# Performance work log

Hardware: AMD Instinct MI355X
Metric: run time of the kernel (lower is better)

Reference implementation:

```python
import math
import jax, jax.numpy as jnp
from jax import lax

D_MODEL = 1024
BATCH = 2
SEQ = 8192
DEPTH = 1
DEC_BATCH = 8
DEC_SEQ = 4096

HEAD_DIM = 64
SSD_HEADS = 8
SSD_WIDTH = SSD_HEADS * HEAD_DIM
SSD_GROUPS = 2
SSD_STATE = 128
SSD_CONV = 5
SSD_CHUNK = 128
ATT_HEADS = 8
ATT_WIDTH = ATT_HEADS * HEAD_DIM
MIX_WIDTH = SSD_WIDTH + ATT_WIDTH
DILATED_PATTERNS = ((128, 1), (512, 4), (2048, 16))
ROPE_DIMS = HEAD_DIM // 4
ROPE_THETA = 500000.0
MEM_LEN = 256
XATT_HEADS = 4
XATT_HEAD_DIM = D_MODEL // XATT_HEADS
D_FF = 4 * D_MODEL
EPS = 1e-6
NEG_INF = -1e30
CONV_CH = SSD_WIDTH + 2 * SSD_GROUPS * SSD_STATE
OFF_Z = 0
OFF_XBC = OFF_Z + SSD_WIDTH
OFF_DT = OFF_XBC + CONV_CH
OFF_Q = OFF_DT + 2 * SSD_HEADS
OFF_K = OFF_Q + ATT_WIDTH
OFF_V = OFF_K + ATT_WIDTH
IN_COLS = OFF_V + ATT_WIDTH


def rmsnorm(x, g):
    xf = x.astype(jnp.float32)
    y = xf * lax.rsqrt(jnp.mean(xf * xf, axis=-1, keepdims=True) + EPS)
    return (y * g.astype(jnp.float32)).astype(x.dtype)


def rope_partial(t, pos):
    half = ROPE_DIMS // 2
    inv_freq = jnp.power(jnp.float32(ROPE_THETA), -jnp.arange(half, dtype=jnp.float32) / half)
    ang = pos.astype(jnp.float32)[:, None] * inv_freq[None, :]
    cos = jnp.cos(ang)[:, None, :]
    sin = jnp.sin(ang)[:, None, :]
    t1 = t[..., :half]
    t2 = t[..., half:ROPE_DIMS]
    return jnp.concatenate([t1 * cos - t2 * sin, t2 * cos + t1 * sin, t[..., ROPE_DIMS:]], axis=-1)


def centred_depthwise_conv(u, w, b):
    pad = (SSD_CONV - 1) // 2
    out = lax.conv_general_dilated(u, w[:, None, :].astype(u.dtype), window_strides=(1,),
                                   padding=[(pad, pad)], dimension_numbers=('NWC', 'WIO', 'NWC'),
                                   feature_group_count=u.shape[-1])
    return out + b.astype(u.dtype)


def ssd_chunked_scan(x, dt, A, Bm, Cm):
    bsz, l, h, p = x.shape
    g, n = Bm.shape[2], Bm.shape[3]
    r = h // g
    q = SSD_CHUNK
    c = l // q
    x = x.reshape(bsz, c, q, g, r, p)
    dt = dt.reshape(bsz, c, q, g, r)
    Bm = Bm.reshape(bsz, c, q, g, n)
    Cm = Cm.reshape(bsz, c, q, g, n)
    a_cs = jnp.cumsum(dt * A.reshape(g, r), axis=2)
    xdt = x * dt[..., None]
    causal = jnp.tril(jnp.ones((q, q), dtype=bool))[:, :, None, None]
    seg = a_cs[:, :, :, None] - a_cs[:, :, None, :]
    lmat = jnp.where(causal, jnp.exp(jnp.where(causal, seg, 0.0)), 0.0)
    cb = jnp.einsum('bcign,bcjgn->bcijg', Cm, Bm)
    y_diag = jnp.einsum('bcijg,bcijgr,bcjgrp->bcigrp', cb, lmat, xdt)
    decay_to_end = jnp.exp(a_cs[:, :, -1:] - a_cs)
    chunk_states = jnp.einsum('bcjgn,bcjgr,bcjgrp->bcgrpn', Bm, decay_to_end, xdt)
    chunk_decay = jnp.exp(a_cs[:, :, -1])

    def step(carry, inp):
        st, dec = inp
        return carry * dec[..., None, None] + st, carry

    init = jnp.zeros((bsz, g, r, p, n), jnp.float32)
    _, prev = lax.scan(step, init, (jnp.moveaxis(chunk_states, 1, 0), jnp.moveaxis(chunk_decay, 1, 0)))
    prev = jnp.moveaxis(prev, 0, 1)
    y_off = jnp.einsum('bcign,bcgrpn,bcigr->bcigrp', Cm, prev, jnp.exp(a_cs))
    return (y_diag + y_off).reshape(bsz, l, h, p)


def ssd_mixer(u_z, u_xbc, u_dt, conv_w, conv_b, A_log, dt_bias, D, norm_g):
    bsz, s, _ = u_z.shape
    xbc = jax.nn.silu(centred_depthwise_conv(u_xbc, conv_w, conv_b)).astype(jnp.float32)
    xs = xbc[..., :SSD_WIDTH].reshape(bsz, s, SSD_HEADS, HEAD_DIM)
    nbc = SSD_GROUPS * SSD_STATE
    Bm = xbc[..., SSD_WIDTH:SSD_WIDTH + nbc].reshape(bsz, s, SSD_GROUPS, SSD_STATE)
    Cm = xbc[..., SSD_WIDTH + nbc:].reshape(bsz, s, SSD_GROUPS, SSD_STATE)
    dt = jax.nn.softplus(u_dt.astype(jnp.float32).reshape(bsz, s, 2, SSD_HEADS) + dt_bias.astype(jnp.float32))
    A = -jnp.exp(A_log.astype(jnp.float32))
    flip = lambda t: jnp.flip(t, axis=1)
    y_fwd = ssd_chunked_scan(xs, dt[:, :, 0], A[0], Bm, Cm)
    y_bwd = flip(ssd_chunked_scan(flip(xs), flip(dt[:, :, 1]), A[1], flip(Bm), flip(Cm)))
    y = (y_fwd + y_bwd + D.astype(jnp.float32)[:, None] * xs).reshape(bsz, s, SSD_WIDTH)
    y = y * jax.nn.silu(u_z.astype(jnp.float32))
    return rmsnorm(y, norm_g)


def band_pattern(q, k, v, dil, half):
    bsz, s, h, e = q.shape
    L = s // dil
    blk = half
    nb = -(-L // blk)
    Lp = nb * blk

    def to_classes(t, lo, hi):
        t = t.reshape(bsz, L, dil, h, e).transpose(0, 2, 1, 3, 4)
        return jnp.pad(t, ((0, 0), (0, 0), (lo, hi), (0, 0), (0, 0)))

    def windows(t):
        tr = to_classes(t, blk, Lp - L + blk).reshape(bsz, dil, nb + 2, blk, h, e)
        return jnp.concatenate([tr[:, :, :-2], tr[:, :, 1:-1], tr[:, :, 2:]], axis=3)

    qc = to_classes(q, 0, Lp - L).reshape(bsz, dil, nb, blk, h, e)
    kw = windows(k)
    vw = windows(v)
    ii = jnp.arange(blk)[:, None]
    tt = jnp.arange(3 * blk)[None, :]
    delta = tt - blk - ii
    m_k = jnp.arange(nb)[:, None, None] * blk - blk + tt[None]
    valid = (jnp.abs(delta) <= half)[None] & (m_k >= 0) & (m_k < L)
    scores = jnp.einsum('bdnihe,bdnthe->bdnhit', qc, kw) / math.sqrt(e)
    scores = jnp.where(valid[:, None], scores, NEG_INF)
    mx = jnp.max(scores, axis=-1, keepdims=True)
    pr = jnp.exp(scores - mx)
    den = jnp.sum(pr, axis=-1)
    o = jnp.einsum('bdnhit,bdnthe->bdnihe', pr, vw) / jnp.moveaxis(den, 3, 4)[..., None]
    lse = jnp.moveaxis(mx[..., 0] + jnp.log(den), 3, 4)

    def from_classes(t):
        tail = t.shape[4:]
        t = t.reshape(bsz, dil, Lp, *tail)[:, :, :L]
        return jnp.swapaxes(t, 1, 2).reshape(bsz, s, *tail)

    return from_classes(o), from_classes(lse)


def dilated_attention(q, k, v):
    outs = []
    lses = []
    for window, dil in DILATED_PATTERNS:
        o, lse = band_pattern(q, k, v, dil, window // (2 * dil))
        outs.append(o)
        lses.append(lse)
    w = jax.nn.softmax(jnp.stack(lses, axis=0), axis=0)
    return jnp.sum(w[..., None] * jnp.stack(outs, axis=0), axis=0)


def attention_mixer(u_q, u_k, u_v, q_g, k_g, out_g):
    bsz, s, _ = u_q.shape
    pos = jnp.arange(s)
    shp = (bsz, s, ATT_HEADS, HEAD_DIM)
    q = rope_partial(rmsnorm(u_q.reshape(shp).astype(jnp.float32), q_g), pos)
    k = rope_partial(rmsnorm(u_k.reshape(shp).astype(jnp.float32), k_g), pos)
    v = u_v.reshape(shp).astype(jnp.float32)
    o = dilated_attention(q, k, v).reshape(bsz, s, ATT_WIDTH)
    return rmsnorm(o, out_g)


def memory_cross_attention(hn, memn, wq, wkv, q_g, k_g, wo):
    bsz, s, _ = hn.shape
    m = memn.shape[1]
    q = (hn @ wq).reshape(bsz, s, XATT_HEADS, XATT_HEAD_DIM).astype(jnp.float32)
    kv = (memn @ wkv).reshape(bsz, m, 2, XATT_HEADS, XATT_HEAD_DIM).astype(jnp.float32)
    q = rmsnorm(q, q_g)
    k = rmsnorm(kv[:, :, 0], k_g)
    v = kv[:, :, 1]
    sc = jnp.einsum('bshe,bmhe->bhsm', q, k) / math.sqrt(XATT_HEAD_DIM)
    p = jax.nn.softmax(sc, axis=-1)
    o = jnp.einsum('bhsm,bmhe->bshe', p, v).reshape(bsz, s, D_MODEL)
    return o.astype(hn.dtype) @ wo


def encoder_layer(x, mem, p):
    u = rmsnorm(x, p['mix_norm_g']) @ p['w_in']
    ssd_out = ssd_mixer(u[..., OFF_Z:OFF_XBC], u[..., OFF_XBC:OFF_DT], u[..., OFF_DT:OFF_Q],
                        p['conv_w'], p['conv_b'], p['ssd_A_log'], p['ssd_dt_bias'], p['ssd_D'],
                        p['ssd_norm_g'])
    att_out = attention_mixer(u[..., OFF_Q:OFF_K], u[..., OFF_K:OFF_V], u[..., OFF_V:IN_COLS],
                              p['att_q_norm_g'], p['att_k_norm_g'], p['att_out_norm_g'])
    h = x + jnp.concatenate([ssd_out, att_out], axis=-1).astype(x.dtype) @ p['w_out']
    h = h + memory_cross_attention(rmsnorm(h, p['xatt_norm_g']), rmsnorm(mem, p['mem_norm_g']),
                                   p['xatt_wq'], p['xatt_wkv'], p['xatt_q_norm_g'],
                                   p['xatt_k_norm_g'], p['xatt_wo'])
    hm = rmsnorm(h, p['mlp_norm_g'])
    return h + jnp.square(jax.nn.relu(hm @ p['mlp_w1'])) @ p['mlp_w2']


def trunk(x, mem, params):
    for layer in range(DEPTH):
        x = encoder_layer(x, mem, {name: arr[layer] for name, arr in params.items()})
    return x


def setup_inputs(seed: int = 0) -> dict:
    key = jax.random.key(seed)
    ks = jax.random.split(key, 32)
    f32 = jnp.float32
    nrm = lambda k, shape, scale: jax.random.normal(k, shape, f32) * scale
    gain = lambda k, n: 1.0 + 0.02 * jax.random.normal(k, (DEPTH, n), f32)
    dt0 = jnp.exp(jax.random.uniform(ks[8], (DEPTH, 2, SSD_HEADS), f32, math.log(1e-3), math.log(1e-1)))
    return {
        'x_prompt': nrm(ks[0], (BATCH, SEQ, D_MODEL), 1.0),
        'x_sample': nrm(ks[1], (DEC_BATCH, DEC_SEQ, D_MODEL), 1.0),
        'mem_prompt': nrm(ks[2], (BATCH, MEM_LEN, D_MODEL), 1.0),
        'mem_sample': nrm(ks[3], (DEC_BATCH, MEM_LEN, D_MODEL), 1.0),
        'mix_norm_g': gain(ks[4], D_MODEL),
        'w_in': nrm(ks[5], (DEPTH, D_MODEL, IN_COLS), D_MODEL ** -0.5),
        'conv_w': nrm(ks[6], (DEPTH, SSD_CONV, CONV_CH), SSD_CONV ** -0.5),
        'conv_b': nrm(ks[7], (DEPTH, CONV_CH), 0.02),
        'ssd_A_log': jnp.log(jax.random.uniform(ks[9], (DEPTH, 2, SSD_HEADS), f32, 1.0, 16.0)),
        'ssd_dt_bias': dt0 + jnp.log(-jnp.expm1(-dt0)),
        'ssd_D': 1.0 + 0.02 * jax.random.normal(ks[10], (DEPTH, SSD_HEADS), f32),
        'ssd_norm_g': gain(ks[11], SSD_WIDTH),
        'att_q_norm_g': gain(ks[12], HEAD_DIM),
        'att_k_norm_g': gain(ks[13], HEAD_DIM),
        'att_out_norm_g': gain(ks[14], ATT_WIDTH),
        'w_out': nrm(ks[15], (DEPTH, MIX_WIDTH, D_MODEL), MIX_WIDTH ** -0.5),
        'xatt_norm_g': gain(ks[16], D_MODEL),
        'mem_norm_g': gain(ks[17], D_MODEL),
        'xatt_wq': nrm(ks[18], (DEPTH, D_MODEL, D_MODEL), D_MODEL ** -0.5),
        'xatt_wkv': nrm(ks[19], (DEPTH, D_MODEL, 2 * D_MODEL), D_MODEL ** -0.5),
        'xatt_q_norm_g': gain(ks[20], XATT_HEAD_DIM),
        'xatt_k_norm_g': gain(ks[21], XATT_HEAD_DIM),
        'xatt_wo': nrm(ks[22], (DEPTH, D_MODEL, D_MODEL), D_MODEL ** -0.5),
        'mlp_norm_g': gain(ks[23], D_MODEL),
        'mlp_w1': nrm(ks[24], (DEPTH, D_MODEL, D_FF), D_MODEL ** -0.5),
        'mlp_w2': nrm(ks[25], (DEPTH, D_FF, D_MODEL), D_FF ** -0.5),
    }


# ... rest of the reference not shown
```

## Files before the change

### kernel.hip

```cpp
#include <hip/hip_runtime.h>
#include <hip/hip_cooperative_groups.h>
#include <cstdio>
#include <cstdint>
namespace cg = cooperative_groups;
namespace pg8 {
#define PG8_LAS __attribute__((address_space(3)))
typedef unsigned short bf16_t;
typedef short bf16x8 __attribute__((ext_vector_type(8)));
typedef float f32x4 __attribute__((ext_vector_type(4)));
typedef unsigned u32x4 __attribute__((ext_vector_type(4)));
constexpr int BM = 256, BK = 64, HALF = 128, HTB = HALF * BK * 2  , STAGE_BYTES = 8 * HTB, NXCD = 8, WGM = 8;

__host__ __device__ __forceinline__ int lds_byte(int r, int c) { const int st = (r >> 4) * 2 + (c >> 5), rr = r & 15, cc = c & 31, ob = rr * 64 + cc * 2; return st * 1024 + (ob ^ (((ob >> 9) & 1) << 5)); }
__host__ __device__ __forceinline__ void stage_rc(int b, int& R, int& C) { const int st = b / 1024, sb = b % 1024, swz = sb ^ (((sb >> 9) & 1) << 5); R = (st >> 1) * 16 + swz / 64; C = (st & 1) * 32 + (swz % 64) / 2; }
__host__ __device__ __forceinline__ int perm32(int rho) { const int n = rho >> 4, i = rho & 15; return 8 * (i >> 2) + 4 * n + (i & 3); }

struct Unit { int pm, pn; };
struct Gemm { const bf16_t* A; const bf16_t* Bt; int M, N, K; };

struct StaticOrder {
    int nM, nN, nwg, G, c;
    __host__ __device__ void init(int M, int N, int G_, int c_) { nM = M / BM; nN = N / BM; nwg = nM * nN; G = G_; c = c_; }
    __host__ __device__ bool next(int i, Unit& u) const {
        const long L = (long)i * G + c; if (L >= nwg) return false;
// ... 54 lines not shown
        PG8_WAIT_V(6); PG8_BAR;
    } else {
        PG8_STAGE(PG8_SB(0, 0), cB, voffB); PG8_STAGE(PG8_SA(0, 0), cA, voffA); PG8_STAGE(PG8_SB(0, 1), cB + hstep, voffB); PG8_STAGE(PG8_SA(0, 1), cA + hstep, voffA);
        if (wr == 1) PG8_BAR;
        PG8_WAIT_V(4); PG8_BAR;
        PG8_STAGE(PG8_SB(1, 0), cB + kstep, voffB); PG8_STAGE(PG8_SA(1, 0), cA + kstep, voffA); PG8_STAGE(PG8_SB(1, 1), cB + hstep + kstep, voffB);
        PG8_WAIT_V(6); PG8_BAR;
    }
    for (;;) {
        const bool has_next = S.next(ui + 1, nxt);
        const char* nA = has_next ? (const char*)g.A + (size_t)nxt.pm * tstep : cA; const char* nB = has_next ? (const char*)g.Bt + (size_t)nxt.pn * tstep : cB;
        for (int t = 0; t < nt; t += 2) {
            const bool last = (t == nt - 2);
            const char* a1 = cA + (size_t)(t + 1) * kstep;
            const char* a2 = last ? nA : cA + (size_t)(t + 2) * kstep; const char* b2 = last ? nB : cB + (size_t)(t + 2) * kstep;
            const char* a3 = a2 + kstep; const char* b3 = b2 + kstep;
            if (last && has_next) S.a_ready(nxt);
            if constexpr (SP2) {
            PG8_LDB(B0, 0, 0); PG8_LDB(B1, 0, 1); PG8_SCHED; PG8_LDA(At, 0, 0); PG8_STAGE(PG8_SA(1, 1), a1 + hstep, voffA);
            PG8_WAIT_V(8); PG8_WAIT_L(0); PG8_BAR; PG8_MMA(0, 0, At, B0); PG8_MMA(0, 1, At, B1); PG8_BAR; PG8_SCHED;
            PG8_LDA(At, 0, 1); PG8_STAGE(PG8_SB(0, 0), b2, voffB); PG8_STAGE(PG8_SB(0, 1), b2 + hstep, voffB); PG8_STAGE(PG8_SA(0, 0), a2, voffA);
            PG8_WAIT_V(8); PG8_WAIT_L(0); PG8_BAR; PG8_MMA(1, 0, At, B0); PG8_MMA(1, 1, At, B1); PG8_BAR; PG8_SCHED;
            PG8_LDB(B0, 1, 0); PG8_LDB(B1, 1, 1); PG8_SCHED; PG8_LDA(At, 1, 0); PG8_STAGE(PG8_SA(0, 1), a2 + hstep, voffA);
            PG8_WAIT_V(8); PG8_WAIT_L(0); PG8_BAR; PG8_MMA(0, 0, At, B0); PG8_MMA(0, 1, At, B1); PG8_BAR; PG8_SCHED;
            PG8_LDA(At, 1, 1); PG8_STAGE(PG8_SB(1, 0), b3, voffB); PG8_STAGE(PG8_SB(1, 1), b3 + hstep, voffB); PG8_STAGE(PG8_SA(1, 0), a3, voffA);
            PG8_WAIT_V(8); PG8_WAIT_L(0); PG8_BAR; PG8_MMA(1, 0, At, B0); PG8_MMA(1, 1, At, B1); PG8_BAR; PG8_SCHED;
            } else {
            PG8_LDB(B0, 0, 0); PG8_SCHED; PG8_LDA(At, 0, 0); PG8_STAGE(PG8_SA(1, 1), a1 + hstep, voffA);
            PG8_WAIT_L(8); PG8_BAR; PG8_WAIT_L(0); PG8_MMA(0, 0, At, B0); PG8_BAR; PG8_SCHED;
            PG8_LDB(B1, 0, 1); PG8_STAGE(PG8_SB(0, 0), b2, voffB);
            PG8_BAR; PG8_WAIT_L(0); PG8_MMA(0, 1, At, B1); PG8_BAR;
            PG8_LDA(At, 0, 1); PG8_STAGE(PG8_SA(0, 0), a2, voffA);
            PG8_BAR; PG8_WAIT_L(0); PG8_MMA(1, 0, At, B0); PG8_BAR; PG8_SCHED;
            PG8_STAGE(PG8_SB(0, 1), b2 + hstep, voffB);
            PG8_WAIT_V(6); PG8_BAR; PG8_MMA(1, 1, At, B1); PG8_BAR;
            PG8_LDB(B0, 1, 0); PG8_SCHED; PG8_LDA(At, 1, 0); PG8_STAGE(PG8_SA(0, 1), a2 + hstep, voffA);
            PG8_WAIT_L(8); PG8_BAR; PG8_WAIT_L(0); PG8_MMA(0, 0, At, B0); PG8_BAR; PG8_SCHED;
            PG8_LDB(B1, 1, 1); PG8_STAGE(PG8_SB(1, 0), b3, voffB);
            PG8_BAR; PG8_WAIT_L(0); PG8_MMA(0, 1, At, B1); PG8_BAR;
            PG8_LDA(At, 1, 1); PG8_STAGE(PG8_SA(1, 0), a3, voffA);
            PG8_BAR; PG8_WAIT_L(0); PG8_MMA(1, 0, At, B0); PG8_BAR; PG8_SCHED;
            PG8_STAGE(PG8_SB(1, 1), b3 + hstep, voffB);
            PG8_WAIT_V(6); PG8_BAR; PG8_MMA(1, 1, At, B1); PG8_BAR;
            }
        }
        if constexpr (ALIGN_EPI) { if (wr == 0) PG8_BAR; }
        if constexpr (!Epi::AFTER_DRAIN) { E(acc, cur, wr, wc, fr, fq); S.done(cur); }
        if (!has_next) break;
#pragma unroll
        for (int a = 0; a < 2; ++a)
#pragma unroll
            for (int b = 0; b < 2; ++b)
#pragma unroll
                for (int m = 0; m < 4; ++m)
#pragma unroll
                    for (int n = 0; n < 2; ++n) acc[a][b][m][n] = (f32x4){0.f, 0.f, 0.f, 0.f};
        cur = nxt; cA = nA; cB = nB; ++ui;
        if constexpr (ALIGN_EPI) { if (wr == 1) PG8_BAR; }
    }
    PG8_WAIT_V(0);
    if constexpr (!ALIGN_EPI) { if (wr == 0) PG8_BAR; }
    PG8_BAR;
    if constexpr (Epi::AFTER_DRAIN) { E.fused(acc, cur, wr, wc, fr, fq, lds, wid, lane); S.done(cur); }
#undef PG8_SA
#undef PG8_SB
#undef PG8_STAGE
#undef PG8_LDA
#undef PG8_LDB
#undef PG8_MMA
#undef PG8_WAIT_V
#undef PG8_WAIT_L
#undef PG8_BAR
#undef PG8_SCHED
}
}
namespace pg8 {
constexpr int TPROMPT = 16384;
template <int MODE> struct EpiG {
    static constexpr bool PERM = true, AFTER_DRAIN = false;
    bf16_t* ob; int ldb; float* of; const float* r0; const float* r1; float* ssq; const float* rin; size_t split_stride; float* dt; const bf16_t* rb;
    __device__ __forceinline__ void operator()(const f32x4 (&acc)[2][2][4][2], const Unit& u, int wr, int wc, int fr, int fq) const {
        const int row0 = u.pm * BM + wr * 64 + fr; const int colt = u.pn * BM; const int cl = wc * 32 + 8 * fq;
        if (MODE == 2 || MODE == 5 || MODE == 7) {
            f32x4 ca[2][2]; u32x4 cb[2];
            { const int row = row0;
              if (MODE == 2) { const float* rp = (row < TPROMPT ? r0 + (size_t)row * 1024 : r1 + (size_t)(row - TPROMPT) * 1024) + colt + cl;
#pragma unroll
                  for (int bj = 0; bj < 2; ++bj) { ca[bj][0] = *(const f32x4*)(rp + bj * HALF); ca[bj][1] = *(const f32x4*)(rp + bj * HALF + 4); } }
              else { const bf16_t* rp = rb + (size_t)row * 1024 + colt + cl;
#pragma unroll
                  for (int bj = 0; bj < 2; ++bj) cb[bj] = *(const u32x4*)(rp + bj * HALF); } }
#pragma unroll
            for (int g = 0; g < 8; ++g) {
                const int ai = g >> 2, m = g & 3; const int row = row0 + ai * HALF + m * 16;
                f32x4 na[2][2]; u32x4 nb[2];
                if (g < 7) { const int nrow = row0 + ((g + 1) >> 2) * HALF + ((g + 1) & 3) * 16;
                    if (MODE == 2) { const float* rp = (nrow < TPROMPT ? r0 + (size_t)nrow * 1024 : r1 + (size_t)(nrow - TPROMPT) * 1024) + colt + cl;
#pragma unroll
                        for (int bj = 0; bj < 2; ++bj) { na[bj][0] = *(const f32x4*)(rp + bj * HALF); na[bj][1] = *(const f32x4*)(rp + bj * HALF + 4); } }
                    else { const bf16_t* rp = rb + (size_t)nrow * 1024 + colt + cl;
#pragma unroll
                        for (int bj = 0; bj < 2; ++bj) nb[bj] = *(const u32x4*)(rp + bj * HALF); } }
                float s = 0.f;
#pragma unroll
                for (int bj = 0; bj < 2; ++bj) {
                    f32x4 v0 = acc[ai][bj][m][0], v1 = acc[ai][bj][m][1];
                    if (MODE == 2) { v0 += ca[bj][0]; v1 += ca[bj][1]; }
                    else { const u32x4 rr = cb[bj];
                        v0[0] += __uint_as_float(rr.x << 16); v0[1] += __uint_as_float(rr.x & 0xffff0000u); v0[2] += __uint_as_float(rr.y << 16); v0[3] += __uint_as_float(rr.y & 0xffff0000u);
                        v1[0] += __uint_as_float(rr.z << 16); v1[1] += __uint_as_float(rr.z & 0xffff0000u); v1[2] += __uint_as_float(rr.w << 16); v1[3] += __uint_as_float(rr.w & 0xffff0000u); }
                    if (MODE == 7) { float* op = of + (size_t)row * 1024 + colt + cl + bj * HALF; *(f32x4*)op = v0; *(f32x4*)(op + 4) = v1; }
                    else { u32x4 w; w.x = cvt_pk_bf16(v0[0], v0[1]); w.y = cvt_pk_bf16(v0[2], v0[3]); w.z = cvt_pk_bf16(v1[0], v1[1]); w.w = cvt_pk_bf16(v1[2], v1[3]);
                        *(u32x4*)(ob + (size_t)row * 1024 + colt + cl + bj * HALF) = w;
                        s += (v0[0] * v0[0] + v0[1] * v0[1]) + (v0[2] * v0[2] + v0[3] * v0[3]) + (v1[0] * v1[0] + v1[1] * v1[1]) + (v1[2] * v1[2] + v1[3] * v1[3]); }
                }
                if (MODE != 7) { s += __shfl_xor(s, 16); s += __shfl_xor(s, 32); if (fq == 0) unsafeAtomicAdd(ssq + row, s); }
                if (g < 7) {
#pragma unroll
                    for (int bj = 0; bj < 2; ++bj) { if (MODE == 2) { ca[bj][0] = na[bj][0]; ca[bj][1] = na[bj][1]; } else cb[bj] = nb[bj]; } }
            }
            return;
        }
        float rsv[2][4];
        if (MODE == 3 || MODE == 6) {
#pragma unroll
            for (int ai = 0; ai < 2; ++ai)
#pragma unroll
                for (int m = 0; m < 4; ++m) rsv[ai][m] = rin[row0 + ai * HALF + m * 16];
#pragma unroll
            for (int ai = 0; ai < 2; ++ai)
#pragma unroll
                for (int m = 0; m < 4; ++m) rsv[ai][m] = 1.0f / sqrtf(rsv[ai][m] * (1.0f / 1024.0f) + 1e-6f);
        }
#pragma unroll
        for (int ai = 0; ai < 2; ++ai)
#pragma unroll
            for (int m = 0; m < 4; ++m) {
                const int row = row0 + ai * HALF + m * 16;
                if (MODE == 0) {
#pragma unroll
                    for (int bj = 0; bj < 2; ++bj) { const f32x4 v0 = acc[ai][bj][m][0], v1 = acc[ai][bj][m][1]; u32x4 w; w.x = cvt_pk_bf16(v0[0], v0[1]); w.y = cvt_pk_bf16(v0[2], v0[3]); w.z = cvt_pk_bf16(v1[0], v1[1]); w.w = cvt_pk_bf16(v1[2], v1[3]);
                        *(u32x4*)(ob + (size_t)row * ldb + colt + cl + bj * HALF) = w; }
                } else if (MODE == 1) {
                    if (u.pn < 12) { bf16_t* base = ob + (size_t)(u.pn >> 1) * split_stride + (size_t)row * 512 + (u.pn & 1) * 256 + cl;
#pragma unroll
                        for (int bj = 0; bj < 2; ++bj) { const f32x4 v0 = acc[ai][bj][m][0], v1 = acc[ai][bj][m][1]; u32x4 w; w.x = cvt_pk_bf16(v0[0], v0[1]); w.y = cvt_pk_bf16(v0[2], v0[3]); w.z = cvt_pk_bf16(v1[0], v1[1]); w.w = cvt_pk_bf16(v1[2], v1[3]);
                            *(u32x4*)(base + bj * HALF) = w; }
                    } else if (wc == 0 && fq < 2) { float* p = dt + (size_t)row * 16 + 8 * fq; *(f32x4*)p = acc[ai][0][m][0]; *(f32x4*)(p + 4) = acc[ai][0][m][1]; }
                } else if (MODE == 2) {
                    const float* rp = (row < TPROMPT ? r0 + (size_t)row * 1024 : r1 + (size_t)(row - TPROMPT) * 1024) + colt + cl; float s = 0.f;
#pragma unroll
                    for (int bj = 0; bj < 2; ++bj) { const f32x4 v0 = acc[ai][bj][m][0] + *(const f32x4*)(rp + bj * HALF), v1 = acc[ai][bj][m][1] + *(const f32x4*)(rp + bj * HALF + 4);
                        u32x4 w; w.x = cvt_pk_bf16(v0[0], v0[1]); w.y = cvt_pk_bf16(v0[2], v0[3]); w.z = cvt_pk_bf16(v1[0], v1[1]); w.w = cvt_pk_bf16(v1[2], v1[3]);
                        *(u32x4*)(ob + (size_t)row * 1024 + colt + cl + bj * HALF) = w;
                        s += (v0[0] * v0[0] + v0[1] * v0[1]) + (v0[2] * v0[2] + v0[3] * v0[3]) + (v1[0] * v1[0] + v1[1] * v1[1]) + (v1[2] * v1[2] + v1[3] * v1[3]); }
                    s += __shfl_xor(s, 16); s += __shfl_xor(s, 32); if (fq == 0) unsafeAtomicAdd(ssq + row, s);
                } else if (MODE == 5 || MODE == 7) {
                    const bf16_t* rp = rb + (size_t)row * 1024 + colt + cl; float s = 0.f;
#pragma unroll
                    for (int bj = 0; bj < 2; ++bj) { const u32x4 rr = *(const u32x4*)(rp + bj * HALF);
                        f32x4 v0 = acc[ai][bj][m][0], v1 = acc[ai][bj][m][1];
                        v0[0] += __uint_as_float(rr.x << 16); v0[1] += __uint_as_float(rr.x & 0xffff0000u); v0[2] += __uint_as_float(rr.y << 16); v0[3] += __uint_as_float(rr.y & 0xffff0000u);
                        v1[0] += __uint_as_float(rr.z << 16); v1[1] += __uint_as_float(rr.z & 0xffff0000u); v1[2] += __uint_as_float(rr.w << 16); v1[3] += __uint_as_float(rr.w & 0xffff0000u);
                        if (MODE == 5) { u32x4 w; w.x = cvt_pk_bf16(v0[0], v0[1]); w.y = cvt_pk_bf16(v0[2], v0[3]); w.z = cvt_pk_bf16(v1[0], v1[1]); w.w = cvt_pk_bf16(v1[2], v1[3]);
                            *(u32x4*)(ob + (size_t)row * 1024 + colt + cl + bj * HALF) = w;
                            s += (v0[0] * v0[0] + v0[1] * v0[1]) + (v0[2] * v0[2] + v0[3] * v0[3]) + (v1[0] * v1[0] + v1[1] * v1[1]) + (v1[2] * v1[2] + v1[3] * v1[3]); }
                        else { float* op = of + (size_t)row * 1024 + colt + cl + bj * HALF; *(f32x4*)op = v0; *(f32x4*)(op + 4) = v1; } }
                    if (MODE == 5) { s += __shfl_xor(s, 16); s += __shfl_xor(s, 32); if (fq == 0) unsafeAtomicAdd(ssq + row, s); }
                } else if (MODE == 3 || MODE == 6) {
                    const float rs = rsv[ai][m]; float s = 0.f;
#pragma unroll
                    for (int bj = 0; bj < 2; ++bj) { f32x4 v0 = acc[ai][bj][m][0] * rs, v1 = acc[ai][bj][m][1] * rs;
                        if (MODE == 6) {
#pragma unroll
                            for (int e = 0; e < 4; ++e) { const float a = fmaxf(v0[e], 0.f), b = fmaxf(v1[e], 0.f); v0[e] = a * a; v1[e] = b * b; } }
                        u32x4 w; w.x = cvt_pk_bf16(v0[0], v0[1]); w.y = cvt_pk_bf16(v0[2], v0[3]); w.z = cvt_pk_bf16(v1[0], v1[1]); w.w = cvt_pk_bf16(v1[2], v1[3]);
                        *(u32x4*)(ob + (size_t)row * ldb + colt + cl + bj * HALF) = w;
                        if (MODE == 3) s += (v0[0] * v0[0] + v0[1] * v0[1]) + (v0[2] * v0[2] + v0[3] * v0[3]) + (v1[0] * v1[0] + v1[1] * v1[1]) + (v1[2] * v1[2] + v1[3] * v1[3]); }
                    if (MODE == 3) { s += __shfl_xor(s, 16); s += __shfl_xor(s, 32); if (fq == 0) unsafeAtomicAdd(ssq + (size_t)row * 4 + u.pn, s); }
                }
            }
    }
};
}
#define LAS __attribute__((address_space(3)))
typedef unsigned short bf16;
typedef unsigned v4u __attribute__((ext_vector_type(4)));
typedef unsigned v2u __attribute__((ext_vector_type(2)));
typedef float f32x4 __attribute__((ext_vector_type(4)));
typedef short bf16x8 __attribute__((ext_vector_type(8)));
typedef short v4i16_t __attribute__((ext_vector_type(4)));

constexpr int T = 49152, TP = 16384, DM = 1024, NMEM = 2560;
constexpr size_t MiB = 1u << 20;
constexpr size_t SLOT = (size_t)T * 512 * 2;
constexpr size_t OFF_WIN = 384 * MiB, OFF_MEMN = 392 * MiB, OFF_KX = 400 * MiB, OFF_VXT = 408 * MiB, OFF_DT = 416 * MiB, OFF_DEC = 420 * MiB;
constexpr size_t OFF_HB2 = 384 * MiB;
constexpr size_t OFF_W1 = 480 * MiB, OFF_W2 = 488 * MiB, OFF_WOUT = 496 * MiB, OFF_WQ = 498 * MiB, OFF_WKV = 500 * MiB, OFF_WO = 504 * MiB, OFF_SSQ = 506 * MiB;
constexpr size_t OFF_BAR = 509 * MiB;
constexpr size_t WS_NEED = 512 * MiB;
constexpr int LDS_BYTES = 147456;
constexpr float EPS = 1e-6f;
constexpr float LOG2E = 1.4426950408889634f;
// ... 629 lines not shown
            store8(MIX + (size_t)row * 1024 + c8 * 8, x); }
    }
}
__device__ __forceinline__ void xattn_unit(const Args& A, LAS unsigned char* lds, int blk, int head, int tid, int lane, int wave) {
    constexpr int XS2 = 528;
    unsigned char* ws = A.ws; const int tb = blk * 128; const int sq = tb < TP ? (tb >> 13) : 2 + ((tb - TP) >> 12);
    const bf16* QX = (const bf16*)(ws + 5 * SLOT); const bf16* KX = (const bf16*)(ws + OFF_KX) + (size_t)sq * 256 * 1024 + head * 256;
    const bf16* VXT = (const bf16*)(ws + OFF_VXT) + (size_t)head * 256 * NMEM + sq * 256; bf16* XO = (bf16*)(ws + 3 * SLOT);
    const float* ssqq = (const float*)(ws + OFF_SSQ) + (size_t)T * 2;
#pragma unroll 4
    for (int i = 0; i < 16; ++i) { const int idx = tid + 512 * i, row = idx >> 5, ch = idx & 31; *(LAS v4u*)(lds + row * XS2 + ch * 16) = *(const v4u*)(KX + (size_t)row * 1024 + ch * 8); }
    float gm = 0.f;
#pragma unroll
    for (int i = 0; i < 4; ++i) gm = fmaxf(gm, fabsf(A.in[20][lane + 64 * i] * A.in[21][lane + 64 * i]));
    gm = wave_max(gm); const float c2 = 16.0f * gm * LOG2E;
    const int kg = lane >> 4, l15 = lane & 15;
    const int tok = tb + 16 * wave + l15;
    const float c1 = (1.0f / sqrtf(ssqq[(size_t)tok * 4 + head] * (1.0f / 256.0f) + EPS)) * (0.0625f * LOG2E);
    bf16x8 qf[8];
#pragma unroll
    for (int ks = 0; ks < 8; ++ks) qf[ks] = *(const bf16x8*)(QX + (size_t)tok * 1024 + head * 256 + 32 * ks + 8 * kg);
    LDSW(); __syncthreads();
    v4u pw[8]; float den = 0.f;
#pragma unroll
    for (int mt = 0; mt < 16; ++mt) {
        f32x4 st = (f32x4){0.f, 0.f, 0.f, 0.f};
#pragma unroll
        for (int ks = 0; ks < 8; ++ks) { const bf16x8 a = *(const LAS bf16x8*)(lds + (16 * mt + l15) * XS2 + (32 * ks + 8 * kg) * 2); st = MFMA16(a, qf[ks], st); }
        float p[4];
#pragma unroll
        for (int e = 0; e < 4; ++e) { p[e] = __builtin_amdgcn_exp2f(st[e] * c1 - c2); den += p[e]; }
        asm volatile("" ::: "memory");
        if (mt & 1) { pw[mt >> 1].z = pk2(p[0], p[1]); pw[mt >> 1].w = pk2(p[2], p[3]); } else { pw[mt >> 1].x = pk2(p[0], p[1]); pw[mt >> 1].y = pk2(p[2], p[3]); }
    }
    __syncthreads();
#pragma unroll 4
    for (int i = 0; i < 16; ++i) { const int idx = tid + 512 * i, row = idx >> 5, ch = idx & 31; *(LAS v4u*)(lds + row * XS2 + ch * 16) = *(const v4u*)(VXT + (size_t)row * NMEM + ch * 8); }
    den += __shfl_xor(den, 16); den += __shfl_xor(den, 32); const float inv = 1.0f / den;
    LDSW(); __syncthreads();
#pragma unroll 2
    for (int dt = 0; dt < 16; ++dt) {
        f32x4 O = (f32x4){0.f, 0.f, 0.f, 0.f};
#pragma unroll
        for (int c = 0; c < 8; ++c) { const LAS unsigned char* vp = lds + (16 * dt + l15) * XS2 + (32 * c + 4 * kg) * 2; const v2u a = *(const LAS v2u*)vp, b = *(const LAS v2u*)(vp + 32);
            const bf16x8 af = __builtin_bit_cast(bf16x8, ((v4u){a.x, a.y, b.x, b.y})); O = MFMA16(af, __builtin_bit_cast(bf16x8, pw[c]), O); }
        v2u w; w.x = pk2(O[0] * inv, O[1] * inv); w.y = pk2(O[2] * inv, O[3] * inv);
        *(v2u*)(XO + (size_t)tok * 1024 + head * 256 + 16 * dt + 4 * kg) = w;
    }
    __syncthreads();
}
#ifndef MK_ONE_LAUNCH
#define MK_ONE_LAUNCH 1
#endif
constexpr int NPHASE = 13;
__global__ void __launch_bounds__(512, 2) hymba_fwd(Args args) {
    extern __shared__ __attribute__((aligned(16))) unsigned char lds_raw[];
    LAS unsigned char* lds = (LAS unsigned char*)lds_raw;
    const int tid = threadIdx.x, lane = tid & 63, wave = __builtin_amdgcn_readfirstlane(tid >> 6);
    unsigned char* ws = args.ws; const int G = gridDim.x;
    const int lo = args.ph_lo, hi = args.ph_hi;
#define IN(k) (lo <= (k) && (k) < hi)
#define SEAM(k) do { if (IN(k) && IN((k) + 1)) xcd_barrier(bar); } while (0)
    using namespace pg8;
    if (tid < 16) ((LAS unsigned*)(lds + LDS_BYTES - 64))[tid] = 0u;
    __syncthreads();
    XcdBarrier bar = xcd_barrier_post((unsigned*)(ws + OFF_BAR), (volatile LAS unsigned*)(lds + LDS_BYTES - 64));
    float* ssq = (float*)(ws + OFF_SSQ);
    int vcu = (int)blockIdx.x, cxcd = (int)blockIdx.x;
    if (args.pad == 0x5a5a5a5a) cg::this_grid().sync();
    if (IN(0)) { phase_prologue(args, lds, tid, lane, wave); } SEAM(0);
    if (lo == 0 && hi > 1) {
        volatile LAS unsigned* stw = (volatile LAS unsigned*)(lds + LDS_BYTES - 64);
        if (tid == 0) { bool even = (G % 8) == 0; const unsigned per = (unsigned)(G / 8);
            for (unsigned j = 0; j < 16; ++j) { const unsigned cnt = xb_ld(&bar.bar[XB_XCNT(j)]); if (cnt != (j < 8 ? per : 0u)) even = false; }
            const unsigned rank = stw[4];
            if (even && bar.x < 8u && rank < per) { stw[5] = bar.x * per + rank; stw[6] = rank * 8u + bar.x; } else { stw[5] = blockIdx.x; stw[6] = blockIdx.x; } }
        __syncthreads();
        vcu = (int)stw[5]; cxcd = (int)stw[6];
    }
    if (IN(1)) {
        { Gemm g{(const bf16_t*)ws, (const bf16_t*)(ws + OFF_WIN), T, 3328, 1024}; StaticOrder S; S.init(T, 3328, G, cxcd);
          EpiG<1> E{(bf16_t*)(ws + 2 * SLOT), 512, nullptr, nullptr, nullptr, nullptr, nullptr, SLOT / 2, (float*)(ws + OFF_DT), nullptr};
          gemm_phase<EpiG<1>, StaticOrder, true, true>(lds, g, S, E); }
        { Gemm g{(const bf16_t*)(ws + OFF_MEMN), (const bf16_t*)(ws + OFF_WKV), NMEM, 1024, 1024}; StaticOrder S; S.init(NMEM, 1024, G, (cxcd + G - (192 % G)) % G);
          EpiG<0> E{(bf16_t*)(ws + OFF_KX), 1024, nullptr, nullptr, nullptr, nullptr, nullptr, 0, nullptr, nullptr};
          gemm_phase<EpiG<0>, StaticOrder, true, true>(lds, g, S, E); }
    } SEAM(1);
    if (IN(2)) { phase_elementwise(args, tid, lane); } SEAM(2);
    if (IN(3)) {
        for (int u = blockIdx.x; u < 768; u += G) ssd_states_unit(args, lds, u >> 1, u & 1, tid, lane, wave);
        if (!(args.flags & 1)) for (int v = vcu; v < 1536; v += G) dattn_unit(args, lds, v % 192, v / 192, tid, lane, wave, args.flags);
    } SEAM(3);
    if (IN(4)) {
        phase_scan(args, tid);
        { Gemm g{(const bf16_t*)(ws + OFF_WKV) + (size_t)1024 * 1024, (const bf16_t*)(ws + OFF_MEMN), 1024, NMEM, 1024}; StaticOrder S; S.init(1024, NMEM, G, ((int)blockIdx.x + G - (192 % G)) % G);
          EpiG<0> E{(bf16_t*)(ws + OFF_VXT), NMEM, nullptr, nullptr, nullptr, nullptr, nullptr, 0, nullptr, nullptr};
          gemm_phase<EpiG<0>, StaticOrder, true, true>(lds, g, S, E); }
    } SEAM(4);
    if (IN(5)) { for (int u = blockIdx.x; u < 768; u += G) ssd_out_unit(args, lds, u >> 1, u & 1, tid, lane, wave); } SEAM(5);
    if (IN(6)) { phase_mixnorm(args, tid); phase_kxnorm(args, tid); } SEAM(6);
    if (IN(7)) {
        Gemm g{(const bf16_t*)(ws + 3 * SLOT), (const bf16_t*)(ws + OFF_WOUT), T, 1024, 1024}; StaticOrder S; S.init(T, 1024, G, cxcd);
        EpiG<2> E{(bf16_t*)ws, 1024, nullptr, args.in[0], args.in[1], ssq, nullptr, 0, nullptr, nullptr};
        gemm_phase<EpiG<2>, StaticOrder, true, true>(lds, g, S, E);
    } SEAM(7);
    if (IN(8)) {
        Gemm g{(const bf16_t*)ws, (const bf16_t*)(ws + OFF_WQ), T, 1024, 1024}; StaticOrder S; S.init(T, 1024, G, cxcd);
        EpiG<3> E{(bf16_t*)(ws + 5 * SLOT), 1024, nullptr, nullptr, nullptr, ssq + (size_t)T * 2, ssq, 0, nullptr};
        gemm_phase<EpiG<3>, StaticOrder, true, true>(lds, g, S, E);
    } SEAM(8);
    if (IN(9)) { for (int v = vcu; v < 1536; v += G) xattn_unit(args, lds, v % 384, v / 384, tid, lane, wave); } SEAM(9);
    if (IN(10)) {
        Gemm g{(const bf16_t*)(ws + 3 * SLOT), (const bf16_t*)(ws + OFF_WO), T, 1024, 1024}; StaticOrder S; S.init(T, 1024, G, cxcd);
        EpiG<5> E{(bf16_t*)(ws + OFF_HB2), 1024, nullptr, nullptr, nullptr, ssq + T, nullptr, 0, nullptr, (const bf16_t*)ws};
        gemm_phase<EpiG<5>, StaticOrder, true, true>(lds, g, S, E);
    } SEAM(10);
    if (IN(11)) {
        Gemm g{(const bf16_t*)(ws + OFF_HB2), (const bf16_t*)(ws + OFF_W1), T, 4096, 1024}; StaticOrder S; S.init(T, 4096, G, cxcd);
        EpiG<6> E{(bf16_t*)ws, 4096, nullptr, nullptr, nullptr, nullptr, ssq + T, 0, nullptr};
        gemm_phase<EpiG<6>, StaticOrder, true, true>(lds, g, S, E);
    } SEAM(11);
    if (IN(12)) {
        Gemm g{(const bf16_t*)ws, (const bf16_t*)(ws + OFF_W2), T, 1024, 4096}; StaticOrder S; S.init(T, 1024, G, cxcd);
        EpiG<7> E{nullptr, 0, args.out, nullptr, nullptr, nullptr, nullptr, 0, nullptr, (const bf16_t*)(ws + OFF_HB2)};
        gemm_phase<EpiG<7>, StaticOrder, true, true>(lds, g, S, E);
    }
#undef IN
#undef SEAM
}

extern "C" void kernel_launch(void* const* d_in, const int* in_sizes, int n_in, void* d_out, int out_size, void* d_ws, size_t ws_size, hipStream_t stream) {
    static int grid = 0;
    if (grid == 0) {
        if (n_in != 26 || out_size != T * 1024 || ws_size < WS_NEED) { fprintf(stderr, "kernel_launch: unexpected shapes (n_in %d out %d ws %zu)\n", n_in, out_size, ws_size); grid = -1; return; }
        int dev = 0, cus = 0, per_cu = 0;
        (void)hipGetDevice(&dev); (void)hipDeviceGetAttribute(&cus, hipDeviceAttributeMultiprocessorCount, dev);
        if (hipFuncSetAttribute((const void*)hymba_fwd, hipFuncAttributeMaxDynamicSharedMemorySize, LDS_BYTES) != hipSuccess) { fprintf(stderr, "kernel_launch: hipFuncSetAttribute failed\n"); grid = -1; return; }
        (void)hipOccupancyMaxActiveBlocksPerMultiprocessor(&per_cu, (const void*)hymba_fwd, 512, LDS_BYTES);
        if (per_cu < 1) per_cu = 1;
        grid = cus * per_cu; (void)hipGetLastError();
    }
    if (grid < 0) return;
    (void)hipMemsetAsync((char*)d_ws + OFF_BAR, 0, 16384, stream);
    Args a{};
    for (int i = 0; i < 26; ++i) a.in[i] = (const float*)d_in[i];
    a.out = (float*)d_out; a.ws = (unsigned char*)d_ws;
#if MK_ONE_LAUNCH
    void* kargs[] = {&a};
#ifdef PROBE_K
    a.ph_lo = 0; a.ph_hi = PROBE_K + 1; a.flags = PROBE_FLAGS;
    (void)hipLaunchCooperativeKernel((const void*)hymba_fwd, dim3(grid), dim3(512), kargs, LDS_BYTES, stream);
    (void)hipMemsetAsync((char*)d_ws + OFF_BAR, 0, 16384, stream);
#endif
    a.ph_lo = 0; a.ph_hi = NPHASE; a.flags = 0;
    hipError_t e = hipLaunchCooperativeKernel((const void*)hymba_fwd, dim3(grid), dim3(512), kargs, LDS_BYTES, stream);
    if (e != hipSuccess) fprintf(stderr, "cooperative launch failed: %s (grid %d)\n", hipGetErrorString(e), grid);
#else
    for (int p = 0; p < NPHASE; ++p) { a.ph_lo = p; a.ph_hi = p + 1; hipLaunchKernelGGL(hymba_fwd, dim3(grid), dim3(512), LDS_BYTES, stream, a); }
#endif
}
```

Before: 2.294 ms.

## Deepen residual prefetch in GEMM epilogue and move memory K projection to scan phase

The residual-add epilogue now keeps residual loads one or two row-groups ahead in a register array instead of a single rotating next-buffer. The bf16 path, with its smaller loads, gets a deeper lookahead to hide global load latency behind the stores and atomics. Separately, the memory-K projection GEMM moves out of the input-projection phase into the scan phase, beside the V projection, with a shifted start offset. The aim is to balance work across phases and fill idle blocks during the scan, at the cost of higher register pressure in the epilogue.

```diff
diff --git a/kernel.hip b/kernel.hip
--- a/kernel.hip
+++ b/kernel.hip
@@ -160,31 +160,25 @@
     __device__ __forceinline__ void operator()(const f32x4 (&acc)[2][2][4][2], const Unit& u, int wr, int wc, int fr, int fq) const {
         const int row0 = u.pm * BM + wr * 64 + fr; const int colt = u.pn * BM; const int cl = wc * 32 + 8 * fq;
         if (MODE == 2 || MODE == 5 || MODE == 7) {
-            f32x4 ca[2][2]; u32x4 cb[2];
-            { const int row = row0;
-              if (MODE == 2) { const float* rp = (row < TPROMPT ? r0 + (size_t)row * 1024 : r1 + (size_t)(row - TPROMPT) * 1024) + colt + cl;
-#pragma unroll
-                  for (int bj = 0; bj < 2; ++bj) { ca[bj][0] = *(const f32x4*)(rp + bj * HALF); ca[bj][1] = *(const f32x4*)(rp + bj * HALF + 4); } }
-              else { const bf16_t* rp = rb + (size_t)row * 1024 + colt + cl;
-#pragma unroll
-                  for (int bj = 0; bj < 2; ++bj) cb[bj] = *(const u32x4*)(rp + bj * HALF); } }
+            f32x4 ra[8][2][2]; u32x4 rv[8][2];
+            constexpr int AHEAD = (MODE == 2) ? 1 : 2;
+#define EPI_LDRES(g_) do { const int nrow_ = row0 + ((g_) >> 2) * HALF + ((g_) & 3) * 16; \
+                if (MODE == 2) { const float* rp_ = (nrow_ < TPROMPT ? r0 + (size_t)nrow_ * 1024 : r1 + (size_t)(nrow_ - TPROMPT) * 1024) + colt + cl; \
+                    _Pragma("unroll") for (int bj = 0; bj < 2; ++bj) { ra[g_][bj][0] = *(const f32x4*)(rp_ + bj * HALF); ra[g_][bj][1] = *(const f32x4*)(rp_ + bj * HALF + 4); } } \
+                else { const bf16_t* rp_ = rb + (size_t)nrow_ * 1024 + colt + cl; \
+                    _Pragma("unroll") for (int bj = 0; bj < 2; ++bj) rv[g_][bj] = *(const u32x4*)(rp_ + bj * HALF); } } while (0)
+#pragma unroll
+            for (int g = 0; g < AHEAD; ++g) EPI_LDRES(g);
 #pragma unroll
             for (int g = 0; g < 8; ++g) {
                 const int ai = g >> 2, m = g & 3; const int row = row0 + ai * HALF + m * 16;
-                f32x4 na[2][2]; u32x4 nb[2];
-                if (g < 7) { const int nrow = row0 + ((g + 1) >> 2) * HALF + ((g + 1) & 3) * 16;
-                    if (MODE == 2) { const float* rp = (nrow < TPROMPT ? r0 + (size_t)nrow * 1024 : r1 + (size_t)(nrow - TPROMPT) * 1024) + colt + cl;
-#pragma unroll
-                        for (int bj = 0; bj < 2; ++bj) { na[bj][0] = *(const f32x4*)(rp + bj * HALF); na[bj][1] = *(const f32x4*)(rp + bj * HALF + 4); } }
-                    else { const bf16_t* rp = rb + (size_t)nrow * 1024 + colt + cl;
-#pragma unroll
-                        for (int bj = 0; bj < 2; ++bj) nb[bj] = *(const u32x4*)(rp + bj * HALF); } }
+                if (g + AHEAD < 8) EPI_LDRES(g + AHEAD);
                 float s = 0.f;
 #pragma unroll
                 for (int bj = 0; bj < 2; ++bj) {
                     f32x4 v0 = acc[ai][bj][m][0], v1 = acc[ai][bj][m][1];
-                    if (MODE == 2) { v0 += ca[bj][0]; v1 += ca[bj][1]; }
-                    else { const u32x4 rr = cb[bj];
+                    if (MODE == 2) { v0 += ra[g][bj][0]; v1 += ra[g][bj][1]; }
+                    else { const u32x4 rr = rv[g][bj];
                         v0[0] += __uint_as_float(rr.x << 16); v0[1] += __uint_as_float(rr.x & 0xffff0000u); v0[2] += __uint_as_float(rr.y << 16); v0[3] += __uint_as_float(rr.y & 0xffff0000u);
                         v1[0] += __uint_as_float(rr.z << 16); v1[1] += __uint_as_float(rr.z & 0xffff0000u); v1[2] += __uint_as_float(rr.w << 16); v1[3] += __uint_as_float(rr.w & 0xffff0000u); }
                     if (MODE == 7) { float* op = of + (size_t)row * 1024 + colt + cl + bj * HALF; *(f32x4*)op = v0; *(f32x4*)(op + 4) = v1; }
@@ -193,10 +187,8 @@
                         s += (v0[0] * v0[0] + v0[1] * v0[1]) + (v0[2] * v0[2] + v0[3] * v0[3]) + (v1[0] * v1[0] + v1[1] * v1[1]) + (v1[2] * v1[2] + v1[3] * v1[3]); }
                 }
                 if (MODE != 7) { s += __shfl_xor(s, 16); s += __shfl_xor(s, 32); if (fq == 0) unsafeAtomicAdd(ssq + row, s); }
-                if (g < 7) {
-#pragma unroll
-                    for (int bj = 0; bj < 2; ++bj) { if (MODE == 2) { ca[bj][0] = na[bj][0]; ca[bj][1] = na[bj][1]; } else cb[bj] = nb[bj]; } }
             }
+#undef EPI_LDRES
             return;
         }
         float rsv[2][4];
@@ -992,9 +984,6 @@
         { Gemm g{(const bf16_t*)ws, (const bf16_t*)(ws + OFF_WIN), T, 3328, 1024}; StaticOrder S; S.init(T, 3328, G, cxcd);
           EpiG<1> E{(bf16_t*)(ws + 2 * SLOT), 512, nullptr, nullptr, nullptr, nullptr, nullptr, SLOT / 2, (float*)(ws + OFF_DT), nullptr};
           gemm_phase<EpiG<1>, StaticOrder, true, true>(lds, g, S, E); }
-        { Gemm g{(const bf16_t*)(ws + OFF_MEMN), (const bf16_t*)(ws + OFF_WKV), NMEM, 1024, 1024}; StaticOrder S; S.init(NMEM, 1024, G, (cxcd + G - (192 % G)) % G);
-          EpiG<0> E{(bf16_t*)(ws + OFF_KX), 1024, nullptr, nullptr, nullptr, nullptr, nullptr, 0, nullptr, nullptr};
-          gemm_phase<EpiG<0>, StaticOrder, true, true>(lds, g, S, E); }
     } SEAM(1);
     if (IN(2)) { phase_elementwise(args, tid, lane); } SEAM(2);
     if (IN(3)) {
@@ -1003,7 +992,10 @@
     } SEAM(3);
     if (IN(4)) {
         phase_scan(args, tid);
-        { Gemm g{(const bf16_t*)(ws + OFF_WKV) + (size_t)1024 * 1024, (const bf16_t*)(ws + OFF_MEMN), 1024, NMEM, 1024}; StaticOrder S; S.init(1024, NMEM, G, ((int)blockIdx.x + G - (192 % G)) % G);
+        { Gemm g{(const bf16_t*)(ws + OFF_MEMN), (const bf16_t*)(ws + OFF_WKV), NMEM, 1024, 1024}; StaticOrder S; S.init(NMEM, 1024, G, ((int)blockIdx.x + G - (192 % G)) % G);
+          EpiG<0> E{(bf16_t*)(ws + OFF_KX), 1024, nullptr, nullptr, nullptr, nullptr, nullptr, 0, nullptr, nullptr};
+          gemm_phase<EpiG<0>, StaticOrder, true, true>(lds, g, S, E); }
+        { Gemm g{(const bf16_t*)(ws + OFF_WKV) + (size_t)1024 * 1024, (const bf16_t*)(ws + OFF_MEMN), 1024, NMEM, 1024}; StaticOrder S; S.init(1024, NMEM, G, ((int)blockIdx.x + G - (232 % G)) % G);
           EpiG<0> E{(bf16_t*)(ws + OFF_VXT), NMEM, nullptr, nullptr, nullptr, nullptr, nullptr, 0, nullptr, nullptr};
           gemm_phase<EpiG<0>, StaticOrder, true, true>(lds, g, S, E); }
     } SEAM(4);
```

New measurement: 2.289 ms. No clear change (-0.3%).
